# Kernel tuning notes

Hardware: AMD Instinct MI355X
Metric: run time of the kernel (lower is better)

## Reference

```python
import math
import jax
import jax.numpy as jnp
from jax import lax

D_MODEL = 1024
BATCH = 8
SEQ = 2048
DEPTH = 4

GRID_W = 64
CTX_LEN = 256
N_MIXERS = 4
N_MOD = 9
D_FF = 2816
ROPE_THETA = 10000.0
Q_BLOCK = 128
NEG_INF = -1e30
EPS = 1e-6

DA_HEAD_DIM = 64
DA_HEADS = D_MODEL // (2 * DA_HEAD_DIM)
GQA_HEAD_DIM = 64
GQA_HEADS = D_MODEL // GQA_HEAD_DIM
GQA_KV_HEADS = 4
GQA_GROUP = GQA_HEADS // GQA_KV_HEADS
MLA_HEADS = 16
MLA_Q_LORA = 256
MLA_KV_LORA = 128
MLA_NOPE = 64
MLA_ROPE = 32
MLA_V = 64
NA_HEAD_DIM = 64
NA_HEADS = D_MODEL // NA_HEAD_DIM
NA_WIN_ROWS = 8
NA_WIN_COLS = 16


def rms_norm(x, g):
    xf = x.astype(jnp.float32)
    y = xf * lax.rsqrt(jnp.mean(xf * xf, axis=-1, keepdims=True) + EPS)
    return (y * g.astype(jnp.float32)).astype(x.dtype)


def modulate(x, g, shift, scale):
    return rms_norm(x, g) * (1 + scale) + shift


def swiglu(h, w_in, w_out):
    gate, up = jnp.split(h @ w_in, 2, axis=-1)
    return (jax.nn.silu(gate) * up) @ w_out


def axial_rope(x, row, col):
    rd = x.shape[-1]
    half = rd // 2
    nf = half // 2
    inv_freq = ROPE_THETA ** (-jnp.arange(nf, dtype=jnp.float32) / nf)

    def rot(xh, pos):
        ang = pos.astype(jnp.float32)[:, None] * inv_freq
        shape = (ang.shape[0],) + (1,) * (x.ndim - 3) + (nf,)
        cos = jnp.cos(ang).reshape(shape).astype(x.dtype)
        sin = jnp.sin(ang).reshape(shape).astype(x.dtype)
        x1, x2 = jnp.split(xh, 2, axis=-1)
        return jnp.concatenate([x1 * cos - x2 * sin, x1 * sin + x2 * cos], axis=-1)

    return jnp.concatenate([rot(x[..., :half], row), rot(x[..., half:], col)], axis=-1)


def sweep_query_blocks(attend, q):
    b, l = q.shape[:2]
    nb = l // Q_BLOCK
    qb = jnp.moveaxis(q.reshape((b, nb, Q_BLOCK) + q.shape[2:]), 1, 0)
    out = lax.map(attend, qb)
    return jnp.moveaxis(out, 0, 1).reshape((b, l) + out.shape[3:])


def gqa_attend(q, k, v, scale):
    s = jnp.einsum("bqhgd,bkhd->bhgqk", q, k).astype(jnp.float32) * scale
    p = jax.nn.softmax(s, axis=-1).astype(v.dtype)
    return jnp.einsum("bhgqk,bkhd->bqhgd", p, v)


def _da_project(t, w_qkv):
    bt, lt, _ = t.shape
    q, k, v = jnp.split(t @ w_qkv, 3, axis=-1)
    q = q.reshape(bt, lt, DA_HEADS, 2, DA_HEAD_DIM)
    k = k.reshape(bt, lt, DA_HEADS, 2, DA_HEAD_DIM)
    v = v.reshape(bt, lt, DA_HEADS, 2 * DA_HEAD_DIM)
    return q, k, v


def _diff_attend(q, k, v, lam):
    s = jnp.einsum("bqhmd,bkhmd->bhmqk", q, k).astype(jnp.float32) * DA_HEAD_DIM ** -0.5
    p = jax.nn.softmax(s, axis=-1)
    p = (p[:, :, 0] - lam * p[:, :, 1]).astype(v.dtype)
    return jnp.einsum("bhqk,bkhe->bqhe", p, v)


def diff_attention(h, hc, w_qkv, lam_q1, lam_k1, lam_q2, lam_k2, subln_g, w_o, layer_idx, row, col, with_ctx):
    b, l, _ = h.shape
    lam_init = 0.8 - 0.6 * math.exp(-0.3 * layer_idx)
    lam = (jnp.exp(jnp.sum(lam_q1 * lam_k1).astype(jnp.float32))
           - jnp.exp(jnp.sum(lam_q2 * lam_k2).astype(jnp.float32)) + lam_init)
    q, k, v = _da_project(h, w_qkv)
    qc, kc, vc = _da_project(hc, w_qkv)
    q = axial_rope(q, row, col)
    k = axial_rope(k, row, col)
    k_all = jnp.concatenate([k, kc], axis=1)
    v_all = jnp.concatenate([v, vc], axis=1)

    def finish(o):
        o = rms_norm(o, subln_g) * (1 - lam_init)
        return o.reshape(o.shape[0], o.shape[1], -1) @ w_o

    y = finish(sweep_query_blocks(lambda qb: _diff_attend(qb, k_all, v_all, lam), q))
    yc = finish(_diff_attend(qc, kc, vc, lam)) if with_ctx else None
    return y, yc


def _gqa_project(t, w_qkv, q_norm_g, k_norm_g):
    bt, lt, _ = t.shape
    q, k, v = jnp.split(t @ w_qkv, [GQA_HEADS * GQA_HEAD_DIM, (GQA_HEADS + GQA_KV_HEADS) * GQA_HEAD_DIM], axis=-1)
    q = rms_norm(q.reshape(bt, lt, GQA_KV_HEADS, GQA_GROUP, GQA_HEAD_DIM), q_norm_g)
    k = rms_norm(k.reshape(bt, lt, GQA_KV_HEADS, GQA_HEAD_DIM), k_norm_g)
    v = v.reshape(bt, lt, GQA_KV_HEADS, GQA_HEAD_DIM)
    return q, k, v


def gqa_attention(h, hc, w_qkv, q_norm_g, k_norm_g, w_o, row, col, with_ctx):
    scale = GQA_HEAD_DIM ** -0.5
    q, k, v = _gqa_project(h, w_qkv, q_norm_g, k_norm_g)
    qc, kc, vc = _gqa_project(hc, w_qkv, q_norm_g, k_norm_g)
    q = axial_rope(q, row, col)
    k = axial_rope(k, row, col)
    k_all = jnp.concatenate([k, kc], axis=1)
    v_all = jnp.concatenate([v, vc], axis=1)
    o = sweep_query_blocks(lambda qb: gqa_attend(qb, k_all, v_all, scale), q)
    y = o.reshape(o.shape[0], o.shape[1], -1) @ w_o
    yc = None
    if with_ctx:
        oc = gqa_attend(qc, kc, vc, scale)
        yc = oc.reshape(oc.shape[0], oc.shape[1], -1) @ w_o
    return y, yc


def _mla_project(t, w_down, q_norm_g, kv_norm_g, w_uq, w_ukv, row, col):
    bt, lt, _ = t.shape
    cq, ckv, k_pe = jnp.split(t @ w_down, [MLA_Q_LORA, MLA_Q_LORA + MLA_KV_LORA], axis=-1)
    q = (rms_norm(cq, q_norm_g) @ w_uq).reshape(bt, lt, MLA_HEADS, MLA_NOPE + MLA_ROPE)
    kv = (rms_norm(ckv, kv_norm_g) @ w_ukv).reshape(bt, lt, MLA_HEADS, MLA_NOPE + MLA_V)
    q_nope, q_pe = jnp.split(q, [MLA_NOPE], axis=-1)
    k_nope, v = jnp.split(kv, [MLA_NOPE], axis=-1)
    k_pe = k_pe[:, :, None, :]
    if row is not None:
        q_pe = axial_rope(q_pe, row, col)
        k_pe = axial_rope(k_pe, row, col)
    q = jnp.concatenate([q_nope, q_pe], axis=-1)[:, :, :, None, :]
    k = jnp.concatenate([k_nope, jnp.broadcast_to(k_pe, (bt, lt, MLA_HEADS, MLA_ROPE))], axis=-1)
    return q, k, v


def mla_attention(h, hc, w_down, q_norm_g, kv_norm_g, w_uq, w_ukv, w_o, row, col, with_ctx):
    scale = (MLA_NOPE + MLA_ROPE) ** -0.5
    q, k, v = _mla_project(h, w_down, q_norm_g, kv_norm_g, w_uq, w_ukv, row, col)
    qc, kc, vc = _mla_project(hc, w_down, q_norm_g, kv_norm_g, w_uq, w_ukv, None, None)
    k_all = jnp.concatenate([k, kc], axis=1)
    v_all = jnp.concatenate([v, vc], axis=1)
    o = sweep_query_blocks(lambda qb: gqa_attend(qb, k_all, v_all, scale), q)
    y = o.reshape(o.shape[0], o.shape[1], -1) @ w_o
    yc = None
    if with_ctx:
        oc = gqa_attend(qc, kc, vc, scale)
        yc = oc.reshape(oc.shape[0], oc.shape[1], -1) @ w_o
    return y, yc


def _na_project(t, w_qkv):
    bt, lt, _ = t.shape
    q, k, v = jnp.split(t @ w_qkv, 3, axis=-1)
    shp = (bt, lt, NA_HEADS, NA_HEAD_DIM)
    return q.reshape(shp), k.reshape(shp), v.reshape(shp)


def neighbourhood_attention(h, hc, w_qkv, rpb, w_o, with_ctx):
    b, l, _ = h.shape
    rows = l // GRID_W
    wr = min(NA_WIN_ROWS, rows)
    scale = NA_HEAD_DIM ** -0.5
    q, k, v = _na_project(h, w_qkv)
    qc, kc, vc = _na_project(hc, w_qkv)
    q = q.reshape(b, rows, GRID_W, NA_HEADS, NA_HEAD_DIM)
    k = k.reshape(b, rows, GRID_W, NA_HEADS, NA_HEAD_DIM)
    v = v.reshape(b, rows, GRID_W, NA_HEADS, NA_HEAD_DIM)

    cols = jnp.arange(GRID_W)
    col_start = jnp.clip(cols - NA_WIN_COLS // 2, 0, GRID_W - NA_WIN_COLS)
    col_in = (cols[None, :] >= col_start[:, None]) & (cols[None, :] < col_start[:, None] + NA_WIN_COLS)
    col_idx = jnp.clip(cols[None, :] - cols[:, None] + NA_WIN_COLS - 1, 0, 2 * NA_WIN_COLS - 2)
    row_ids = jnp.arange(rows)
    row_start = jnp.clip(row_ids - wr // 2, 0, rows - wr)

    def attend_row(args):
        q_r, r, rs = args
        k_band = lax.dynamic_slice_in_dim(k, rs, wr, axis=1)
        v_band = lax.dynamic_slice_in_dim(v, rs, wr, axis=1)
        row_idx = rs + jnp.arange(wr) - r + (NA_WIN_ROWS - 1)
        bias = jnp.transpose(rpb[:, row_idx][:, :, col_idx], (0, 2, 1, 3)).astype(jnp.float32)
        s_nb = jnp.einsum("bqhd,bjkhd->bhqjk", q_r, k_band).astype(jnp.float32) * scale + bias
        s_nb = jnp.where(col_in[:, None, :], s_nb, NEG_INF).reshape(b, NA_HEADS, GRID_W, wr * GRID_W)
        s_cx = jnp.einsum("bqhd,bchd->bhqc", q_r, kc).astype(jnp.float32) * scale
        p = jax.nn.softmax(jnp.concatenate([s_nb, s_cx], axis=-1), axis=-1).astype(v.dtype)
        p_nb = p[..., :wr * GRID_W].reshape(b, NA_HEADS, GRID_W, wr, GRID_W)
        p_cx = p[..., wr * GRID_W:]
        return (jnp.einsum("bhqjk,bjkhd->bqhd", p_nb, v_band)
                + jnp.einsum("bhqc,bchd->bqhd", p_cx, vc))

    o = lax.map(attend_row, (jnp.moveaxis(q, 1, 0), row_ids, row_start))
    y = jnp.moveaxis(o, 0, 1).reshape(b, l, NA_HEADS * NA_HEAD_DIM) @ w_o
    yc = None
    if with_ctx:
        oc = gqa_attend(qc[:, :, :, None, :], kc, vc, scale)
        yc = oc.reshape(oc.shape[0], oc.shape[1], -1) @ w_o
    return y, yc


def setup_inputs(seed: int = 0) -> dict:
    key = jax.random.key(seed)
    keys = iter(jax.random.split(key, 32))
    f32 = jnp.float32
    D = D_MODEL

    def normal(shape, std):
        return jax.random.normal(next(keys), shape, f32) * std

    def gain(shape):
        return 1.0 + normal(shape, 0.05)

    n_a, n_b, n_c, n_d = [len(range(m, DEPTH, N_MIXERS)) for m in range(N_MIXERS)]
    da_width = DA_HEADS * 2 * DA_HEAD_DIM
    gqa_width = GQA_HEADS * GQA_HEAD_DIM
    na_width = NA_HEADS * NA_HEAD_DIM
    return {
        "x": normal((BATCH, SEQ, D), 1.0),
        "c": normal((BATCH, D), 1.0),
        "ctx": normal((BATCH, CTX_LEN, D), 1.0),
        "c_ctx": normal((D,), 1.0),
        "w_mod": normal((DEPTH, D, N_MOD * D), 0.5 * D ** -0.5),
        "b_mod": normal((DEPTH, N_MOD * D), 0.02),
        "norm_g": gain((DEPTH, 3, D)),
        "w_ffn_in": normal((DEPTH, 2, D, 2 * D_FF), D ** -0.5),
        "w_ffn_out": normal((DEPTH, 2, D_FF, D), D_FF ** -0.5),
        "da_w_qkv": normal((n_a, D, 3 * da_width), D ** -0.5),
        "da_lam_q1": normal((n_a, DA_HEAD_DIM), 0.1),
        "da_lam_k1": normal((n_a, DA_HEAD_DIM), 0.1),
        "da_lam_q2": normal((n_a, DA_HEAD_DIM), 0.1),
        "da_lam_k2": normal((n_a, DA_HEAD_DIM), 0.1),
        "da_subln_g": gain((n_a, 2 * DA_HEAD_DIM)),
# ... rest of the reference not shown
```

## Files before the change

kernel.hip:

```cpp
#include <hip/hip_runtime.h>
#include <hip/hip_cooperative_groups.h>
#include <cstdio>
#include <cstdint>
namespace cg = cooperative_groups;
namespace pg8 {
#define PG8_LAS __attribute__((address_space(3)))
typedef unsigned short bf16_t;
typedef short bf16x8 __attribute__((ext_vector_type(8)));
typedef float f32x4 __attribute__((ext_vector_type(4)));
typedef unsigned u32x4 __attribute__((ext_vector_type(4)));
constexpr int BM = 256, BK = 64, HALF = 128, HTB = HALF * BK * 2  , STAGE_BYTES = 8 * HTB, NXCD = 8, WGM = 8;

__host__ __device__ __forceinline__ int lds_byte(int r, int c) { const int st = (r >> 4) * 2 + (c >> 5), rr = r & 15, cc = c & 31, ob = rr * 64 + cc * 2; return st * 1024 + (ob ^ (((ob >> 9) & 1) << 5)); }
__host__ __device__ __forceinline__ void stage_rc(int b, int& R, int& C) { const int st = b / 1024, sb = b % 1024, swz = sb ^ (((sb >> 9) & 1) << 5); R = (st >> 1) * 16 + swz / 64; C = (st & 1) * 32 + (swz % 64) / 2; }
__host__ __device__ __forceinline__ int perm32(int rho) { const int n = rho >> 4, i = rho & 15; return 8 * (i >> 2) + 4 * n + (i & 3); }

struct Unit { int pm, pn; };
struct Gemm { const bf16_t* A; const bf16_t* Bt; int M, N, K; };

struct StaticOrder {
    int nM, nN, nwg, G, c;
    __host__ __device__ void init(int M, int N, int G_, int c_) { nM = M / BM; nN = N / BM; nwg = nM * nN; G = G_; c = c_; }
    __host__ __device__ bool next(int i, Unit& u) const {
        const long L = (long)i * G + c; if (L >= nwg) return false;
// ... 130 lines not shown

namespace pg8 {
typedef unsigned u32x2 __attribute__((ext_vector_type(2)));
__device__ __forceinline__ float silu_f(float g) { return g * __builtin_amdgcn_rcpf(1.0f + __builtin_amdgcn_exp2f(-1.4426950408889634f * g)); }
struct EpiSwiGLU {
    static constexpr bool PERM = true, AFTER_DRAIN = false;
    bf16_t* O; int ldc;
    __device__ __forceinline__ void operator()(const f32x4 (&acc)[2][2][4][2], const Unit& u, int wr, int wc, int fr, int fq) const {
        const int row0 = u.pm * BM + wr * 64 + fr, col0 = u.pn * HALF + wc * 32 + 8 * fq;
#pragma unroll
        for (int ai = 0; ai < 2; ++ai)
#pragma unroll
            for (int m = 0; m < 4; ++m) {
                bf16_t* p = O + (size_t)(row0 + ai * HALF + m * 16) * ldc + col0;
                const f32x4 g0 = acc[ai][0][m][0], g1 = acc[ai][0][m][1], u0 = acc[ai][1][m][0], u1 = acc[ai][1][m][1];
                u32x4 w;
                w.x = cvt_pk_bf16(silu_f(g0[0]) * u0[0], silu_f(g0[1]) * u0[1]);
                w.y = cvt_pk_bf16(silu_f(g0[2]) * u0[2], silu_f(g0[3]) * u0[3]);
                w.z = cvt_pk_bf16(silu_f(g1[0]) * u1[0], silu_f(g1[1]) * u1[1]);
                w.w = cvt_pk_bf16(silu_f(g1[2]) * u1[2], silu_f(g1[3]) * u1[3]);
                *(u32x4*)p = w;
            }
    }
};
struct EpiResid {
    static constexpr bool PERM = false, AFTER_DRAIN = false;
    float* X; const float* gate; float gs;
    __device__ __forceinline__ void operator()(const f32x4 (&acc)[2][2][4][2], const Unit& u, int wr, int wc, int fr, int fq) const {
        const int midx = (u.pm % 9 == 8) ? 8 : (u.pm / 9);
        const float* gp = gate + midx * 9216;
        const int row0 = u.pm * BM + wr * 64 + fr, col0 = u.pn * BM + wc * 32 + 4 * fq;
#pragma unroll
        for (int bj = 0; bj < 2; ++bj)
#pragma unroll
            for (int n = 0; n < 2; ++n) {
                const f32x4 gv = *(const f32x4*)(gp + col0 + bj * HALF + n * 16) * gs;
#pragma unroll
                for (int ai = 0; ai < 2; ++ai)
#pragma unroll
                    for (int m = 0; m < 4; ++m) {
                        float* p = X + (size_t)(row0 + ai * HALF + m * 16) * 1024 + col0 + bj * HALF + n * 16;
                        f32x4 x = *(const f32x4*)p; x += gv * acc[ai][bj][m][n]; *(f32x4*)p = x;
                    }
                asm volatile("" ::: "memory");
            }
    }
};
struct EpiStore {
    static constexpr bool PERM = true, AFTER_DRAIN = false;
    bf16_t* O; int ldc;
    __device__ __forceinline__ void operator()(const f32x4 (&acc)[2][2][4][2], const Unit& u, int wr, int wc, int fr, int fq) const {
        const int row0 = u.pm * BM + wr * 64 + fr, col0 = u.pn * BM + wc * 32 + 8 * fq;
#pragma unroll
        for (int ai = 0; ai < 2; ++ai)
#pragma unroll
            for (int m = 0; m < 4; ++m) {
                bf16_t* p = O + (size_t)(row0 + ai * HALF + m * 16) * ldc + col0;
#pragma unroll
                for (int bj = 0; bj < 2; ++bj) {
                    const f32x4 v0 = acc[ai][bj][m][0], v1 = acc[ai][bj][m][1];
                    u32x4 w; w.x = cvt_pk_bf16(v0[0], v0[1]); w.y = cvt_pk_bf16(v0[2], v0[3]); w.z = cvt_pk_bf16(v1[0], v1[1]); w.w = cvt_pk_bf16(v1[2], v1[3]);
                    *(u32x4*)(p + bj * HALF) = w;
                }
            }
    }
};
}

#define LAS __attribute__((address_space(3)))
typedef unsigned short bf16_t;
typedef short bf16x8 __attribute__((ext_vector_type(8)));
typedef short s16x4 __attribute__((ext_vector_type(4)));
typedef float f32x4 __attribute__((ext_vector_type(4)));
typedef float f32x16 __attribute__((ext_vector_type(16)));
typedef unsigned u32x4 __attribute__((ext_vector_type(4)));
typedef unsigned u32x2 __attribute__((ext_vector_type(2)));

constexpr int D = 1024, NB = 8, SEQ = 2048, CTX = 256, TPB = SEQ + CTX  , T = NB * TPB  ;
constexpr int DFF = 2816, NMOD = 9, MODW = NMOD * D  ;
constexpr float EPS = 1e-6f, LOG2E = 1.4426950408889634f;
constexpr int LDS_BYTES = 147456;

constexpr size_t al(size_t x) { return (x + 255) & ~(size_t)255; }
constexpr size_t WS_MOD = 0;
constexpr size_t WS_X = al(WS_MOD + (size_t)4 * 9 * MODW * 4);
constexpr size_t WS_H = al(WS_X + (size_t)T * D * 4);
constexpr size_t WS_ACT = al(WS_H + (size_t)T * D * 2);
constexpr size_t WS_QKV = al(WS_ACT + (size_t)T * DFF * 2);
constexpr size_t WS_O = al(WS_QKV + (size_t)T * 3072 * 2);
constexpr size_t WS_WIN = al(WS_O + (size_t)T * D * 2);
constexpr size_t WS_WOUT = al(WS_WIN + (size_t)8 * 5632 * 1024 * 2);
constexpr size_t WS_WA_QKV = al(WS_WOUT + (size_t)8 * 1024 * 2816 * 2);
constexpr size_t WS_WA_O = al(WS_WA_QKV + (size_t)3072 * 1024 * 2);
constexpr size_t WS_WB_QKV = al(WS_WA_O + (size_t)1024 * 1024 * 2);
constexpr size_t WS_WB_O = al(WS_WB_QKV + (size_t)1536 * 1024 * 2);
constexpr size_t WS_WC_DOWN = al(WS_WB_O + (size_t)1024 * 1024 * 2);
constexpr size_t WS_WC_UQ = al(WS_WC_DOWN + (size_t)512 * 1024 * 2);
constexpr size_t WS_WC_UKV = al(WS_WC_UQ + (size_t)1536 * 256 * 2);
constexpr size_t WS_WC_O = al(WS_WC_UKV + (size_t)2048 * 128 * 2);
constexpr size_t WS_WD_QKV = al(WS_WC_O + (size_t)1024 * 1024 * 2);
constexpr size_t WS_WD_O = al(WS_WD_QKV + (size_t)3072 * 1024 * 2);
constexpr size_t WS_END = al(WS_WD_O + (size_t)1024 * 1024 * 2);
constexpr size_t WS_QM = WS_QKV;
constexpr size_t WS_DOWN = al(WS_QM + (size_t)T * 1536 * 2);
constexpr size_t WS_CQN = al(WS_DOWN + (size_t)T * 512 * 2);
constexpr size_t WS_CKVN = al(WS_CQN + (size_t)T * 256 * 2);
constexpr size_t WS_KPE = al(WS_CKVN + (size_t)T * 128 * 2);
static_assert(WS_KPE + (size_t)T * 32 * 2 <= WS_O, "MLA buffers fit in the QKV region");
constexpr size_t WS_KVM = WS_ACT;
static_assert((size_t)T * 2048 * 2 <= (size_t)T * DFF * 2, "KVM fits in ACT");

struct Args { const float* in[30]; float* out; unsigned char* ws; };

__device__ __forceinline__ float wave_sum(float v) {
#pragma unroll
    for (int o = 1; o < 64; o <<= 1) v += __shfl_xor(v, o);
    return v;
}
__device__ __forceinline__ unsigned f2bf(float f) { unsigned u = __builtin_bit_cast(unsigned, f); return (u + 0x7fffu + ((u >> 16) & 1u)) >> 16; }
typedef float f32x2_t __attribute__((ext_vector_type(2))); typedef __bf16 bf16x2_t __attribute__((ext_vector_type(2)));
__device__ __forceinline__ unsigned pk2(float lo, float hi) { f32x2_t v = {lo, hi}; bf16x2_t r = __builtin_convertvector(v, bf16x2_t); return __builtin_bit_cast(unsigned, r); }
__device__ __forceinline__ float bf_lo(unsigned w) { return __builtin_bit_cast(float, w << 16); }
__device__ __forceinline__ float bf_hi(unsigned w) { return __builtin_bit_cast(float, w & 0xffff0000u); }
__device__ __forceinline__ void rope_cs(int pos, int j, float log2theta_over_nf, float& c, float& s) {
    const float inv = __builtin_amdgcn_exp2f(-(float)j * log2theta_over_nf);
    const float ang = (float)pos * inv;
    c = __cosf(ang); s = __sinf(ang);
}
constexpr float L2T = 13.287712379549449f;

__device__ __forceinline__ void transpose_item(const float* W, int K, int N, bf16_t* WT, int k0, int n0, int dst_row0, LAS float* scr, int lane) {
#pragma unroll 8
    for (int i = 0; i < 32; ++i) { const int kk = 2 * i + (lane >> 5); scr[kk * 33 + (lane & 31)] = W[(size_t)(k0 + kk) * N + n0 + (lane & 31)]; }
    asm volatile("s_waitcnt lgkmcnt(0)" ::: "memory");
    const int c = lane & 7;
#pragma unroll
    for (int j = 0; j < 4; ++j) { const int n = (lane >> 3) + 8 * j; const LAS float* s = scr + (8 * c) * 33 + n;
        u32x4 o; o.x = pk2(s[0 * 33], s[1 * 33]); o.y = pk2(s[2 * 33], s[3 * 33]); o.z = pk2(s[4 * 33], s[5 * 33]); o.w = pk2(s[6 * 33], s[7 * 33]);
        *(u32x4*)(WT + (size_t)(dst_row0 + n) * K + k0 + 8 * c) = o; }
    asm volatile("s_waitcnt lgkmcnt(0)" ::: "memory");
}
__device__ __forceinline__ void conv_item_plain(const float* W, int K, int N, bf16_t* WT, int item, LAS float* scr, int lane) {
    const int nblk = N / 32, kb = item / nblk, nb = item % nblk;
    transpose_item(W, K, N, WT, 64 * kb, 32 * nb, 32 * nb, scr, lane);
}

__device__ __forceinline__ void norm_phase(const float* X, const float* g, const float* modl, int shift_idx, int scale_idx, bf16_t* H, int gw, int ngw, int lane) {
    for (int row = gw; row < T; row += ngw) {
        const int b = row / TPB, t = row - b * TPB, midx = (t >= SEQ) ? 8 : b;
        const float* mp = modl + midx * MODW;
        const f32x4* xr = (const f32x4*)(X + (size_t)row * D) + lane;
        f32x4 v[4]; float ss = 0.f;
#pragma unroll
        for (int j = 0; j < 4; ++j) { v[j] = xr[64 * j]; ss += (v[j].x * v[j].x + v[j].y * v[j].y) + (v[j].z * v[j].z + v[j].w * v[j].w); }
        const float r = 1.0f / sqrtf(wave_sum(ss) * (1.0f / D) + EPS);
        u32x2* o8 = (u32x2*)(H + (size_t)row * D) + lane;
#pragma unroll
        for (int j = 0; j < 4; ++j) {
            const int col = 4 * (lane + 64 * j);
            const f32x4 gg = *(const f32x4*)(g + col), sc = *(const f32x4*)(mp + scale_idx * D + col), sh = *(const f32x4*)(mp + shift_idx * D + col);
            const f32x4 y = (v[j] * r * gg) * (sc + 1.0f) + sh;
            u32x2 w; w.x = pk2(y.x, y.y); w.y = pk2(y.z, y.w); o8[64 * j] = w;
        }
    }
}

template <int MODE> struct ACfg;
// ... 134 lines not shown
#pragma unroll
                for (int d = 0; d < NDB; ++d)
#pragma unroll
                    for (int r = 0; r < 16; ++r) o[d][r] *= alpha;
                bf16x8 pf[2][2];
#pragma unroll
                for (int kb = 0; kb < 2; ++kb)
#pragma unroll
                    for (int sl = 0; sl < 2; ++sl) {
                        u32x4 w;
                        w.x = pk2(s[kb][8 * sl + 0], s[kb][8 * sl + 1]); w.y = pk2(s[kb][8 * sl + 2], s[kb][8 * sl + 3]);
                        w.z = pk2(s[kb][8 * sl + 4], s[kb][8 * sl + 5]); w.w = pk2(s[kb][8 * sl + 6], s[kb][8 * sl + 7]);
                        pf[kb][sl] = __builtin_bit_cast(bf16x8, w);
                    }
#pragma unroll
                for (int d = 0; d < NDB; ++d) {
#pragma unroll
                    for (int kb = 0; kb < 2; ++kb)
#pragma unroll
                        for (int sl = 0; sl < 2; ++sl) {
                            const LAS unsigned char* vp = vb_ + (d * 32 + l31) * RSV + (kb * 32 + sl * 16 + hi * 4) * 2;
                            const s16x4 lo = *(const LAS s16x4*)vp, hi4 = *(const LAS s16x4*)(vp + 16);
                            const bf16x8 va = __builtin_shufflevector(lo, hi4, 0, 1, 2, 3, 4, 5, 6, 7);
                            o[d] = MFMA32(va, pf[kb][sl], o[d]);
                        }
                    if (NDB > 2) __builtin_amdgcn_sched_barrier(0);
                }
            }
            if (it + 1 < nt) ATT_WRITE(cur ^ 1);
            __syncthreads();
        }
        const float lt = l_run + __shfl_xor(l_run, 32);
        const float inv = 1.0f / lt;
        int lane_e = threadIdx.x & 63; asm volatile("" : "+v"(lane_e));
        const int hi_e = lane_e >> 5, l31_e = lane_e & 31;
        int qloc_e;
        if (MODE == 0) qloc_e = (wid & 3) * 32 + l31_e; else if (MODE == 1) qloc_e = (wid & 1) * 32 + l31_e; else qloc_e = wid * 32 + l31_e;
        bf16_t* op = P.o + (rb + qbase + qloc_e) * D + ocol;
        if (MODE != 0) {
#pragma unroll
            for (int d = 0; d < NDB; ++d)
#pragma unroll
                for (int g4 = 0; g4 < 4; ++g4) {
                    u32x2 w; w.x = pk2(o[d][4 * g4] * inv, o[d][4 * g4 + 1] * inv); w.y = pk2(o[d][4 * g4 + 2] * inv, o[d][4 * g4 + 3] * inv);
                    *(u32x2*)(op + d * 32 + 8 * g4 + 4 * hi_e) = w;
                }
        } else {
            LAS float* comb = (LAS float*)lds;
            if (wid >= 4) {
#pragma unroll
                for (int d = 0; d < NDB; ++d)
#pragma unroll
                    for (int r = 0; r < 16; ++r) comb[(((wid - 4) * 64 + d * 16 + r) * 64) + lane_e] = o[d][r] * inv;
            }
            __syncthreads();
            if (wid < 4) {
                float ss = 0.f;
#pragma unroll
                for (int d = 0; d < NDB; ++d) {
#pragma unroll
                    for (int r = 0; r < 16; ++r) { const float v = o[d][r] * inv - P.lam * comb[((wid * 64 + d * 16 + r) * 64) + lane_e]; o[d][r] = v; ss += v * v; }
                    __builtin_amdgcn_sched_barrier(0);
                }
                ss += __shfl_xor(ss, 32);
                const float rn = (1.0f / sqrtf(ss * (1.0f / 128.0f) + EPS)) * 0.8f;
#pragma unroll
                for (int d = 0; d < NDB; ++d)
#pragma unroll
                    for (int g4 = 0; g4 < 4; ++g4) {
                        const int dd = d * 32 + 8 * g4 + 4 * hi_e;
                        const f32x4 gg = *(const f32x4*)(P.subln + dd);
                        u32x2 w; w.x = pk2(o[d][4 * g4] * rn * gg.x, o[d][4 * g4 + 1] * rn * gg.y); w.y = pk2(o[d][4 * g4 + 2] * rn * gg.z, o[d][4 * g4 + 3] * rn * gg.w);
                        *(u32x2*)(op + dd) = w;
                        __builtin_amdgcn_sched_barrier(0);
                    }
            }
            __syncthreads();
        }
#undef ATT_LOAD
#undef ATT_WRITE
    }
}

#ifndef MEGA
#define MEGA 1
#endif
#define CAS __attribute__((address_space(4)))
#define GET_ARGS const CAS Args* ap_ = (const CAS Args*)__builtin_amdgcn_kernarg_segment_ptr(); asm volatile("" : "+s"(ap_)); const CAS Args& a = *ap_
struct Ids { int tid, lane, wid, G, bx, vcu, gw, ngw, gt, ngt; };
__device__ __forceinline__ Ids make_ids() {
    Ids I; { int t_ = threadIdx.x; asm volatile("" : "+v"(t_)); I.tid = t_; } I.lane = I.tid & 63; I.wid = __builtin_amdgcn_readfirstlane(I.tid >> 6);
    { int g_ = gridDim.x, b_ = blockIdx.x; asm volatile("" : "+s"(g_), "+s"(b_)); I.G = g_; I.bx = b_; } I.vcu = (I.G % 8 == 0) ? (I.bx % 8) * (I.G / 8) + I.bx / 8 : I.bx;
    I.gw = I.bx * 8 + I.wid; I.ngw = I.G * 8; I.gt = I.bx * 512 + I.tid; I.ngt = I.G * 512; return I;
}

__device__ __forceinline__ void ph_prologue(LAS unsigned char* lds) { GET_ARGS;
    const Ids I = make_ids(); const int tid = I.tid, lane = I.lane, wid = I.wid, G = I.G, bx = I.bx;
    unsigned char* ws = a.ws;
    float* MOD = (float*)(ws + WS_MOD); float* X = (float*)(ws + WS_X);
    bf16_t* WIN = (bf16_t*)(ws + WS_WIN); bf16_t* WOUT = (bf16_t*)(ws + WS_WOUT);
    LAS float* S = (LAS float*)lds;
    LAS float* RED = (LAS float*)(lds + 36864);
    for (int i = tid; i < 9 * D; i += 512) { const int r = i >> 10, k = i & 1023; const float v = (r < 8) ? a.in[1][r * D + k] : a.in[3][k]; S[i] = v / (1.0f + __expf(-v)); }
    __syncthreads();
    for (int item = bx; item < 4 * 72; item += G) {
        const int layer = item / 72, cb = (item % 72) * 128;
        const float* w = a.in[4] + (size_t)layer * D * MODW + cb + 2 * lane;
        float acc[9][2];
#pragma unroll
        for (int r = 0; r < 9; ++r) { acc[r][0] = 0.f; acc[r][1] = 0.f; }
        const int kbeg = wid * 128;
#pragma unroll 4
        for (int k = kbeg; k < kbeg + 128; ++k) {
            const float2 wv = *(const float2*)(w + (size_t)k * MODW);
#pragma unroll
            for (int r = 0; r < 9; ++r) { const float sv = S[r * D + k]; acc[r][0] += sv * wv.x; acc[r][1] += sv * wv.y; }
        }
#pragma unroll
        for (int r = 0; r < 9; ++r) { RED[(wid * 9 + r) * 128 + 2 * lane] = acc[r][0]; RED[(wid * 9 + r) * 128 + 2 * lane + 1] = acc[r][1]; }
        __syncthreads();
        for (int i = tid; i < 9 * 128; i += 512) { const int r = i >> 7, cc = i & 127; float s = a.in[5][layer * MODW + cb + cc];
#pragma unroll
            for (int w8 = 0; w8 < 8; ++w8) s += RED[(w8 * 9 + r) * 128 + cc];
            MOD[(size_t)(layer * 9 + r) * MODW + cb + cc] = s; }
        __syncthreads();
    }
    for (int i = I.gt; i < T * (D / 4); i += I.ngt) {
        const int row = i >> 8, c4 = i & 255; const int b = row / TPB, t = row - b * TPB;
        const f32x4* src = (t < SEQ) ? (const f32x4*)(a.in[0] + ((size_t)(b * SEQ + t)) * D) : (const f32x4*)(a.in[2] + ((size_t)(b * CTX + (t - SEQ))) * D);
        ((f32x4*)(X + (size_t)row * D))[c4] = src[c4];
    }
    LAS float* scr = (LAS float*)(lds + 73728 + wid * 8704);
    constexpr int I_IN = (D / 64) * (2 * DFF / 32)  , I_OUT = (DFF / 64) * (D / 32)  ;
    constexpr int I_QKV3 = 16 * 96, I_O = 16 * 32, I_QKVB = 16 * 48, I_DOWN = 16 * 13, I_UQ = 4 * 48, I_UKV = 2 * 64;
    constexpr int NITEMS = 8 * I_IN + 8 * I_OUT + 2 * I_QKV3 + 4 * I_O + I_QKVB + I_DOWN + I_UQ + I_UKV;
    for (int it = I.gw; it < NITEMS; it += I.ngw) {
        int r = it;
        if (r < 8 * I_IN) { const int q = r / I_IN, item = r % I_IN; const int nblk = 2 * DFF / 32, kb = item / nblk, nb = item % nblk; const int n0 = 32 * nb;
            const int j = (n0 < DFF) ? n0 : n0 - DFF; const int dst = (j / 128) * 256 + (j % 128) + ((n0 < DFF) ? 0 : 128);
            transpose_item(a.in[7] + (size_t)q * D * 2 * DFF, D, 2 * DFF, WIN + (size_t)q * 2 * DFF * D, 64 * kb, n0, dst, scr, lane); continue; }
        r -= 8 * I_IN;
        if (r < 8 * I_OUT) { const int q = r / I_OUT, item = r % I_OUT; conv_item_plain(a.in[8] + (size_t)q * DFF * D, DFF, D, WOUT + (size_t)q * D * DFF, item, scr, lane); continue; }
        r -= 8 * I_OUT;
        if (r < I_QKV3) { conv_item_plain(a.in[9], D, 3072, (bf16_t*)(ws + WS_WA_QKV), r, scr, lane); continue; } r -= I_QKV3;
        if (r < I_O) { conv_item_plain(a.in[15], D, D, (bf16_t*)(ws + WS_WA_O), r, scr, lane); continue; } r -= I_O;
        if (r < I_QKVB) { conv_item_plain(a.in[16], D, 1536, (bf16_t*)(ws + WS_WB_QKV), r, scr, lane); continue; } r -= I_QKVB;
        if (r < I_O) { conv_item_plain(a.in[19], D, D, (bf16_t*)(ws + WS_WB_O), r, scr, lane); continue; } r -= I_O;
        if (r < I_DOWN) { conv_item_plain(a.in[20], D, 416, (bf16_t*)(ws + WS_WC_DOWN), r, scr, lane); continue; } r -= I_DOWN;
        if (r < I_UQ) { conv_item_plain(a.in[23], 256, 1536, (bf16_t*)(ws + WS_WC_UQ), r, scr, lane); continue; } r -= I_UQ;
        if (r < I_UKV) { conv_item_plain(a.in[24], 128, 2048, (bf16_t*)(ws + WS_WC_UKV), r, scr, lane); continue; } r -= I_UKV;
        if (r < I_O) { conv_item_plain(a.in[25], D, D, (bf16_t*)(ws + WS_WC_O), r, scr, lane); continue; } r -= I_O;
        if (r < I_QKV3) { conv_item_plain(a.in[26], D, 3072, (bf16_t*)(ws + WS_WD_QKV), r, scr, lane); continue; } r -= I_QKV3;
        conv_item_plain(a.in[28], D, D, (bf16_t*)(ws + WS_WD_O), r, scr, lane);
    }
    { u32x4* z = (u32x4*)((bf16_t*)(ws + WS_WC_DOWN) + (size_t)416 * D); for (int i = I.gt; i < 96 * D / 8; i += I.ngt) z[i] = (u32x4){0u, 0u, 0u, 0u}; }
}

__device__ __forceinline__ void ph_norm(int layer, int which) { GET_ARGS;
    const Ids I = make_ids();
    const float* modl = (const float*)(a.ws + WS_MOD) + (size_t)layer * 9 * MODW;
    norm_phase((const float*)(a.ws + WS_X), a.in[6] + (layer * 3 + which) * D, modl, which * 3, which * 3 + 1, (bf16_t*)(a.ws + WS_H), I.gw, I.ngw, I.lane);
}
__device__ __forceinline__ void ph_ffn1(LAS unsigned char* lds, int layer, int half) { GET_ARGS;
    pg8::Gemm g{(const bf16_t*)(a.ws + WS_H), (const bf16_t*)(a.ws + WS_WIN) + (size_t)(layer * 2 + half) * 2 * DFF * D, T, 2 * DFF, D};
    const Ids I = make_ids(); pg8::StaticOrder S; S.init(T, 2 * DFF, I.G, I.bx);
    pg8::EpiSwiGLU E{(bf16_t*)(a.ws + WS_ACT), DFF};
    pg8::gemm_phase<pg8::EpiSwiGLU, pg8::StaticOrder, true, true>(lds, g, S, E);
}
__device__ __forceinline__ void ph_resid(LAS unsigned char* lds, int layer, int half, int kind) { GET_ARGS;
    const float* modl = (const float*)(a.ws + WS_MOD) + (size_t)layer * 9 * MODW;
    pg8::Gemm g; const float* gate; float gs;
    if (kind == 0) { g = pg8::Gemm{(const bf16_t*)(a.ws + WS_ACT), (const bf16_t*)(a.ws + WS_WOUT) + (size_t)(layer * 2 + half) * D * DFF, T, D, DFF}; gate = modl + (half * 6 + 2) * D; gs = 0.5f; }
    else { const size_t wo = (layer == 0) ? WS_WA_O : (layer == 1) ? WS_WB_O : (layer == 2) ? WS_WC_O : WS_WD_O;
        g = pg8::Gemm{(const bf16_t*)(a.ws + WS_O), (const bf16_t*)(a.ws + wo), T, D, D}; gate = modl + 5 * D; gs = 1.0f; }
    const Ids I = make_ids(); pg8::StaticOrder S; S.init(T, D, I.G, I.bx);
    pg8::EpiResid E{(float*)(a.ws + WS_X), gate, gs};
    pg8::gemm_phase<pg8::EpiResid, pg8::StaticOrder, true, true>(lds, g, S, E);
}
__device__ __forceinline__ void ph_proj(LAS unsigned char* lds, int layer, int step) { GET_ARGS;
    unsigned char* ws = a.ws; const bf16_t* H = (const bf16_t*)(ws + WS_H); bf16_t* QKV = (bf16_t*)(ws + WS_QKV);
    pg8::Gemm gd[2]; bf16_t* outp[2]; int ldo[2]; int ng = 1;
    if (layer == 0) { gd[0] = pg8::Gemm{H, (const bf16_t*)(ws + WS_WA_QKV), T, 3072, D}; outp[0] = QKV; ldo[0] = 3072; }
    else if (layer == 1) { gd[0] = pg8::Gemm{H, (const bf16_t*)(ws + WS_WB_QKV), T, 1536, D}; outp[0] = QKV; ldo[0] = 1536; }
    else if (layer == 3) { gd[0] = pg8::Gemm{H, (const bf16_t*)(ws + WS_WD_QKV), T, 3072, D}; outp[0] = QKV; ldo[0] = 3072; }
    else if (step == 0) { gd[0] = pg8::Gemm{H, (const bf16_t*)(ws + WS_WC_DOWN), T, 512, D}; outp[0] = (bf16_t*)(ws + WS_DOWN); ldo[0] = 512; }
    else { gd[0] = pg8::Gemm{(const bf16_t*)(ws + WS_CQN), (const bf16_t*)(ws + WS_WC_UQ), T, 1536, 256}; outp[0] = (bf16_t*)(ws + WS_QM); ldo[0] = 1536;
           gd[1] = pg8::Gemm{(const bf16_t*)(ws + WS_CKVN), (const bf16_t*)(ws + WS_WC_UKV), T, 2048, 128}; outp[1] = (bf16_t*)(ws + WS_KVM); ldo[1] = 2048; ng = 2; }
    if (ng == 1) { gd[1] = gd[0]; outp[1] = outp[0]; ldo[1] = ldo[0]; }
    const pg8::Gemm g0 = gd[0], g1 = gd[1]; bf16_t* const o0 = outp[0]; bf16_t* const o1 = outp[1]; const int l0 = ldo[0], l1 = ldo[1];
    for (int gi = 0; gi < ng; ++gi) {
        pg8::Gemm gg; gg.A = gi ? g1.A : g0.A; gg.Bt = gi ? g1.Bt : g0.Bt; gg.M = T; gg.N = gi ? g1.N : g0.N; gg.K = gi ? g1.K : g0.K;
        const Ids I = make_ids(); pg8::StaticOrder S; S.init(T, gg.N, I.G, I.bx);
        pg8::EpiStore E{gi ? o1 : o0, gi ? l1 : l0};
        pg8::gemm_phase<pg8::EpiStore, pg8::StaticOrder, true, true>(lds, gg, S, E);
    }
}
template <int LS> __device__ __forceinline__ void ph_post() { GET_ARGS;
    const Ids I = make_ids(); const int lane = I.lane; unsigned char* ws = a.ws; bf16_t* QKV = (bf16_t*)(ws + WS_QKV);
    if (LS == 0) {
        for (int i = I.gt; i < NB * SEQ * 256; i += I.ngt) {
            const int e = i & 7, vec = (i >> 3) & 31, lrow = i >> 8; const int b = lrow >> 11, t = lrow & 2047;
            const int hf = e >> 2, jq = e & 3, pos = hf ? (t & 63) : (t >> 6);
            bf16_t* p1 = QKV + ((size_t)b * TPB + t) * 3072 + vec * 64 + hf * 32 + 4 * jq;
            const u32x2 w1 = *(const u32x2*)p1, w2 = *(const u32x2*)(p1 + 16);
            const float x1[4] = {bf_lo(w1.x), bf_hi(w1.x), bf_lo(w1.y), bf_hi(w1.y)}, x2[4] = {bf_lo(w2.x), bf_hi(w2.x), bf_lo(w2.y), bf_hi(w2.y)};
            float o1[4], o2[4];
#pragma unroll
            for (int q = 0; q < 4; ++q) { float c, s; rope_cs(pos, 4 * jq + q, L2T / 16.0f, c, s); o1[q] = x1[q] * c - x2[q] * s; o2[q] = x1[q] * s + x2[q] * c; }
            u32x2 r1, r2; r1.x = pk2(o1[0], o1[1]); r1.y = pk2(o1[2], o1[3]); r2.x = pk2(o2[0], o2[1]); r2.y = pk2(o2[2], o2[3]);
            *(u32x2*)p1 = r1; *(u32x2*)(p1 + 16) = r2;
        }
    } else if (LS == 2) {
        for (int i = I.gt; i < T * 20 * 8; i += I.ngt) {
            const int e = i & 7, rest = i >> 3, vec = rest % 20, row = rest / 20; const int b = row / TPB, t = row - b * TPB;
            const int hf = e >> 2, jq = e & 3, pos = hf ? (t & 63) : (t >> 6);
// ... 24 lines not shown
        bf16_t* CQN = (bf16_t*)(ws + WS_CQN); bf16_t* CKVN = (bf16_t*)(ws + WS_CKVN); bf16_t* KPE = (bf16_t*)(ws + WS_KPE);
        for (int row = I.gw; row < T; row += I.ngw) {
            const int b = row / TPB, t = row - b * TPB;
            const bf16_t* dr = DOWN + (size_t)row * 512;
            const u32x2 wq = *(const u32x2*)(dr + 4 * lane);
            const float q4[4] = {bf_lo(wq.x), bf_hi(wq.x), bf_lo(wq.y), bf_hi(wq.y)};
            const float rq = 1.0f / sqrtf(wave_sum(q4[0] * q4[0] + q4[1] * q4[1] + q4[2] * q4[2] + q4[3] * q4[3]) * (1.0f / 256.0f) + EPS);
            const f32x4 gq = *(const f32x4*)(a.in[21] + 4 * lane);
            u32x2 oq; oq.x = pk2(q4[0] * rq * gq.x, q4[1] * rq * gq.y); oq.y = pk2(q4[2] * rq * gq.z, q4[3] * rq * gq.w);
            *(u32x2*)(CQN + (size_t)row * 256 + 4 * lane) = oq;
            const unsigned wk = *(const unsigned*)(dr + 256 + 2 * lane);
            const float k0 = bf_lo(wk), k1 = bf_hi(wk);
            const float rk = 1.0f / sqrtf(wave_sum(k0 * k0 + k1 * k1) * (1.0f / 128.0f) + EPS);
            *(unsigned*)(CKVN + (size_t)row * 128 + 2 * lane) = pk2(k0 * rk * a.in[22][2 * lane], k1 * rk * a.in[22][2 * lane + 1]);
            if (lane < 4) {
                const int hf = lane >> 1, jq = lane & 1, pos = hf ? (t & 63) : (t >> 6);
                const bf16_t* p1 = dr + 384 + hf * 16 + 4 * jq;
                const u32x2 w1 = *(const u32x2*)p1, w2 = *(const u32x2*)(p1 + 8);
                const float x1[4] = {bf_lo(w1.x), bf_hi(w1.x), bf_lo(w1.y), bf_hi(w1.y)}, x2[4] = {bf_lo(w2.x), bf_hi(w2.x), bf_lo(w2.y), bf_hi(w2.y)};
                float o1[4], o2[4];
#pragma unroll
                for (int q = 0; q < 4; ++q) { float c = 1.f, s = 0.f; if (t < SEQ) rope_cs(pos, 4 * jq + q, L2T / 8.0f, c, s); o1[q] = x1[q] * c - x2[q] * s; o2[q] = x1[q] * s + x2[q] * c; }
                u32x2 r1, r2; r1.x = pk2(o1[0], o1[1]); r1.y = pk2(o1[2], o1[3]); r2.x = pk2(o2[0], o2[1]); r2.y = pk2(o2[2], o2[3]);
                bf16_t* po = KPE + (size_t)row * 32 + hf * 16 + 4 * jq;
                *(u32x2*)po = r1; *(u32x2*)(po + 8) = r2;
            }
        }
    } else if (LS == 5) {
        bf16_t* QM = (bf16_t*)(ws + WS_QM);
        for (int i = I.gt; i < NB * SEQ * 64; i += I.ngt) {
            const int e = i & 3, h = (i >> 2) & 15, lrow = i >> 6; const int b = lrow >> 11, t = lrow & 2047;
            const int hf = e >> 1, jq = e & 1, pos = hf ? (t & 63) : (t >> 6);
            bf16_t* p1 = QM + ((size_t)b * TPB + t) * 1536 + h * 96 + 64 + hf * 16 + 4 * jq;
            const u32x2 w1 = *(const u32x2*)p1, w2 = *(const u32x2*)(p1 + 8);
            const float x1[4] = {bf_lo(w1.x), bf_hi(w1.x), bf_lo(w1.y), bf_hi(w1.y)}, x2[4] = {bf_lo(w2.x), bf_hi(w2.x), bf_lo(w2.y), bf_hi(w2.y)};
            float o1[4], o2[4];
#pragma unroll
            for (int q = 0; q < 4; ++q) { float c, s; rope_cs(pos, 4 * jq + q, L2T / 8.0f, c, s); o1[q] = x1[q] * c - x2[q] * s; o2[q] = x1[q] * s + x2[q] * c; }
            u32x2 r1, r2; r1.x = pk2(o1[0], o1[1]); r1.y = pk2(o1[2], o1[3]); r2.x = pk2(o2[0], o2[1]); r2.y = pk2(o2[2], o2[3]);
            *(u32x2*)p1 = r1; *(u32x2*)(p1 + 8) = r2;
        }
    }
}
template <int L> __device__ __forceinline__ void ph_attn(LAS unsigned char* lds) { GET_ARGS;
    const Ids I = make_ids(); unsigned char* ws = a.ws; const bf16_t* QKV = (const bf16_t*)(ws + WS_QKV); bf16_t* OB = (bf16_t*)(ws + WS_O);
    if (L == 0) {
        float s1 = 0.f, s2 = 0.f;
        for (int i = 0; i < 64; ++i) { s1 += a.in[10][i] * a.in[11][i]; s2 += a.in[12][i] * a.in[13][i]; }
        const float lam = __expf(s1) - __expf(s2) + 0.2f;
        AttnP P{QKV, QKV, nullptr, QKV, OB, 3072, 3072, 3072, nullptr, lam, a.in[14], 0.125f * LOG2E};
        attn_phase<0>(lds, P, I.vcu, I.G);
    } else if (L == 1) {
        AttnP P{QKV, QKV, nullptr, QKV, OB, 1536, 1536, 1536, nullptr, 0.f, nullptr, 0.125f * LOG2E};
        attn_phase<1>(lds, P, I.vcu, I.G);
    } else if (L == 2) {
        AttnP P{(const bf16_t*)(ws + WS_QM), (const bf16_t*)(ws + WS_KVM), (const bf16_t*)(ws + WS_KPE), (const bf16_t*)(ws + WS_KVM), OB, 1536, 2048, 2048, nullptr, 0.f, nullptr, 0.10206207261596575f * LOG2E};
        attn_phase<2>(lds, P, I.vcu, I.G);
    } else {
        AttnP P{QKV, QKV, nullptr, QKV, OB, 3072, 3072, 3072, a.in[27], 0.f, nullptr, 0.125f * LOG2E};
        attn_phase<3>(lds, P, I.vcu, I.G);
    }
}
__device__ __forceinline__ void ph_final() { GET_ARGS;
    const Ids I = make_ids(); const int lane = I.lane; const float* X = (const float*)(a.ws + WS_X);
    for (int lrow = I.gw; lrow < NB * SEQ; lrow += I.ngw) {
        const int b = lrow >> 11, t = lrow & 2047;
        const f32x4* xr = (const f32x4*)(X + ((size_t)b * TPB + t) * D) + lane;
        f32x4 v[4]; float ss = 0.f;
#pragma unroll
        for (int j = 0; j < 4; ++j) { v[j] = xr[64 * j]; ss += (v[j].x * v[j].x + v[j].y * v[j].y) + (v[j].z * v[j].z + v[j].w * v[j].w); }
        const float r = 1.0f / sqrtf(wave_sum(ss) * (1.0f / D) + EPS);
        f32x4* orow = (f32x4*)(a.out + (size_t)lrow * D) + lane;
#pragma unroll
        for (int j = 0; j < 4; ++j) { const f32x4 gg = *(const f32x4*)(a.in[29] + 4 * (lane + 64 * j)); orow[64 * j] = v[j] * r * gg; }
    }
}

#define DYN_LDS extern __shared__ __attribute__((aligned(16))) unsigned char lds_raw[]; LAS unsigned char* lds = (LAS unsigned char*)lds_raw

#if MEGA
__global__ void __launch_bounds__(512, 2) mega_fwd(Args a) {
    DYN_LDS;
    cg::grid_group grid = cg::this_grid();
    ph_prologue(lds);
    grid.sync();
    for (int layer = 0; layer < 4; ++layer) {
        for (int half = 0; half < 2; ++half) {
            ph_norm(layer, half * 2); grid.sync();
            ph_ffn1(lds, layer, half); grid.sync();
            ph_resid(lds, layer, half, 0); grid.sync();
            if (half == 1) break;
            ph_norm(layer, 1); grid.sync();
            ph_proj(lds, layer, 0); grid.sync();
            if (layer == 0) { ph_post<0>(); grid.sync(); ph_attn<0>(lds); }
            else if (layer == 1) { ph_post<2>(); grid.sync(); ph_attn<1>(lds); }
            else if (layer == 2) { ph_post<4>(); grid.sync(); ph_proj(lds, layer, 1); grid.sync(); ph_post<5>(); grid.sync(); ph_attn<2>(lds); }
            else { ph_attn<3>(lds); }
            grid.sync();
            ph_resid(lds, layer, 0, 1); grid.sync();
        }
    }
    ph_final();
}
#else
__global__ void __launch_bounds__(512, 2) k_pro(Args a) { DYN_LDS; ph_prologue(lds); }
__global__ void __launch_bounds__(512, 2) k_norm(Args a, int layer, int which) { ph_norm(layer, which); }
__global__ void __launch_bounds__(512, 2) k_ffn1(Args a, int layer, int half) { DYN_LDS; ph_ffn1(lds, layer, half); }
__global__ void __launch_bounds__(512, 2) k_resid(Args a, int layer, int half, int kind) { DYN_LDS; ph_resid(lds, layer, half, kind); }
__global__ void __launch_bounds__(512, 2) k_proj(Args a, int layer, int step) { DYN_LDS; ph_proj(lds, layer, step); }
template <int LS> __global__ void __launch_bounds__(512, 2) k_post(Args a) { ph_post<LS>(); }
template <int L> __global__ void __launch_bounds__(512, 2) k_attn(Args a) { DYN_LDS; ph_attn<L>(lds); }
__global__ void __launch_bounds__(512, 2) k_final(Args a) { ph_final(); }
#endif

extern "C" void kernel_launch(void* const* d_in, const int* in_sizes, int n_in, void* d_out, int out_size, void* d_ws, size_t ws_size, hipStream_t stream) {
    static int grid = 0;
    if (grid == 0) {
        if (n_in != 30 || ws_size < WS_END) { fprintf(stderr, "kernel_launch: bad inputs n_in %d ws %zu need %zu\n", n_in, ws_size, (size_t)WS_END); grid = -1; return; }
        int dev = 0, cus = 0;
        (void)hipGetDevice(&dev);
        (void)hipDeviceGetAttribute(&cus, hipDeviceAttributeMultiprocessorCount, dev);
#if MEGA
        int per_cu = 0;
        if (hipFuncSetAttribute((const void*)mega_fwd, hipFuncAttributeMaxDynamicSharedMemorySize, LDS_BYTES) != hipSuccess) fprintf(stderr, "kernel_launch: hipFuncSetAttribute failed\n");
        if (hipOccupancyMaxActiveBlocksPerMultiprocessor(&per_cu, (const void*)mega_fwd, 512, LDS_BYTES) != hipSuccess || per_cu < 1) { fprintf(stderr, "kernel_launch: occupancy query gave %d\n", per_cu); per_cu = 1; }
        (void)hipGetLastError();
        grid = cus * per_cu;
#else
        (void)hipFuncSetAttribute((const void*)k_pro, hipFuncAttributeMaxDynamicSharedMemorySize, LDS_BYTES);
        (void)hipFuncSetAttribute((const void*)k_ffn1, hipFuncAttributeMaxDynamicSharedMemorySize, LDS_BYTES);
        (void)hipFuncSetAttribute((const void*)k_resid, hipFuncAttributeMaxDynamicSharedMemorySize, LDS_BYTES);
        (void)hipFuncSetAttribute((const void*)k_proj, hipFuncAttributeMaxDynamicSharedMemorySize, LDS_BYTES);
        (void)hipFuncSetAttribute((const void*)k_attn<0>, hipFuncAttributeMaxDynamicSharedMemorySize, LDS_BYTES);
        (void)hipFuncSetAttribute((const void*)k_attn<1>, hipFuncAttributeMaxDynamicSharedMemorySize, LDS_BYTES);
        (void)hipFuncSetAttribute((const void*)k_attn<2>, hipFuncAttributeMaxDynamicSharedMemorySize, LDS_BYTES);
        (void)hipFuncSetAttribute((const void*)k_attn<3>, hipFuncAttributeMaxDynamicSharedMemorySize, LDS_BYTES);
        (void)hipGetLastError();
        grid = cus;
#endif
        if (grid <= 0) grid = 256;
    }
    if (grid < 0) return;
    Args a{};
    for (int i = 0; i < 30; ++i) a.in[i] = (const float*)d_in[i];
    a.out = (float*)d_out; a.ws = (unsigned char*)d_ws;
#if MEGA
    void* args[] = {&a};
    hipError_t e = hipLaunchCooperativeKernel((const void*)mega_fwd, dim3(grid), dim3(512), args, LDS_BYTES, stream);
    if (e != hipSuccess) fprintf(stderr, "kernel_launch: cooperative launch failed: %s (grid %d)\n", hipGetErrorString(e), grid);
#else
    const dim3 g(grid), b(512);
    hipLaunchKernelGGL(k_pro, g, b, LDS_BYTES, stream, a);
    for (int layer = 0; layer < 4; ++layer) {
        for (int half = 0; half < 2; ++half) {
            hipLaunchKernelGGL(k_norm, g, b, 0, stream, a, layer, half * 2);
            hipLaunchKernelGGL(k_ffn1, g, b, LDS_BYTES, stream, a, layer, half);
            hipLaunchKernelGGL(k_resid, g, b, LDS_BYTES, stream, a, layer, half, 0);
            if (half == 1) break;
            hipLaunchKernelGGL(k_norm, g, b, 0, stream, a, layer, 1);
            hipLaunchKernelGGL(k_proj, g, b, LDS_BYTES, stream, a, layer, 0);
            if (layer == 0) { hipLaunchKernelGGL(k_post<0>, g, b, 0, stream, a); hipLaunchKernelGGL(k_attn<0>, g, b, LDS_BYTES, stream, a); }
            else if (layer == 1) { hipLaunchKernelGGL(k_post<2>, g, b, 0, stream, a); hipLaunchKernelGGL(k_attn<1>, g, b, LDS_BYTES, stream, a); }
            else if (layer == 2) { hipLaunchKernelGGL(k_post<4>, g, b, 0, stream, a); hipLaunchKernelGGL(k_proj, g, b, LDS_BYTES, stream, a, layer, 1);
                                   hipLaunchKernelGGL(k_post<5>, g, b, 0, stream, a); hipLaunchKernelGGL(k_attn<2>, g, b, LDS_BYTES, stream, a); }
            else { hipLaunchKernelGGL(k_attn<3>, g, b, LDS_BYTES, stream, a); }
            hipLaunchKernelGGL(k_resid, g, b, LDS_BYTES, stream, a, layer, 0, 1);
        }
    }
    hipLaunchKernelGGL(k_final, g, b, 0, stream, a);
#endif
}
```

Measured before the change: 6.281 ms.

## Replace cooperative grid.sync with hierarchical per-XCD atomic barrier

```diff
diff --git a/kernel.hip b/kernel.hip
--- a/kernel.hip
+++ b/kernel.hip
@@ -236,7 +236,8 @@
 constexpr int LDS_BYTES = 147456;
 
 constexpr size_t al(size_t x) { return (x + 255) & ~(size_t)255; }
-constexpr size_t WS_MOD = 0;
+constexpr size_t WS_CTL = 0;
+constexpr size_t WS_MOD = 16384;
 constexpr size_t WS_X = al(WS_MOD + (size_t)4 * 9 * MODW * 4);
 constexpr size_t WS_H = al(WS_X + (size_t)T * D * 4);
 constexpr size_t WS_ACT = al(WS_H + (size_t)T * D * 2);
@@ -537,6 +538,74 @@
     }
 }
 
+#define XB_TMO      128
+#define XB_XCNT(j)  (256  + 64 * (j))
+#define XB_XSUB(j)  (1280 + 64 * (j))
+#define XB_XGEN(j)  (2304 + 64 * (j))
+#define XB_TOP      3328
+#define XB_TOPGEN   3392
+#define XCD_BAR_WORDS 3456
+#define XB_SPIN_CAP (1u << 18)
+
+__device__ __forceinline__ unsigned xb_ld(unsigned* p)              { return __hip_atomic_load(p, __ATOMIC_RELAXED, __HIP_MEMORY_SCOPE_AGENT); }
+__device__ __forceinline__ unsigned xb_add(unsigned* p, unsigned v) { return __hip_atomic_fetch_add(p, v, __ATOMIC_RELAXED, __HIP_MEMORY_SCOPE_AGENT); }
+__device__ __forceinline__ unsigned xb_xcc_id() { return (unsigned)__builtin_amdgcn_s_getreg((3 << 11) | 20) & 0xFu; }
+#define XB_SPIN(cond, bar) do { unsigned _sp = 0; while (cond) { __builtin_amdgcn_s_sleep(1); \
+    if ((++_sp & 255u) == 0u) { if (xb_ld(&(bar)[XB_TMO])) break; if (_sp > XB_SPIN_CAP) { atomicAdd(&(bar)[XB_TMO], 1u); break; } } } } while (0)
+
+struct XcdBarrier {
+    unsigned* bar; unsigned x;
+    volatile LAS unsigned* st;
+};
+
+__device__ __forceinline__ XcdBarrier xcd_barrier_post(unsigned* bar, volatile LAS unsigned* st) {
+    XcdBarrier b; b.bar = bar; b.x = xb_xcc_id(); b.st = st;
+    if (threadIdx.x == 0) (void)xb_add(&bar[XB_XCNT(b.x)], 1u);
+    return b;
+}
+__device__ __forceinline__ void xcd_barrier_complete(unsigned* bar, unsigned x, unsigned& nloc, unsigned& nx) {
+    const unsigned G = gridDim.x * gridDim.y * gridDim.z;
+    unsigned sum, cnt, mine, sp = 0u;
+    for (;;) {
+        sum = 0u; cnt = 0u; mine = 0u;
+#pragma unroll
+        for (unsigned j = 0; j < 16; ++j) { const unsigned c = xb_ld(&bar[XB_XCNT(j)]); sum += c; cnt += (c > 0u) ? 1u : 0u; mine = (j == x) ? c : mine; }
+        if (sum == G) break;
+        __builtin_amdgcn_s_sleep(1);
+        if ((++sp & 255u) == 0u) { if (xb_ld(&bar[XB_TMO])) break; if (sp > XB_SPIN_CAP) { atomicAdd(&bar[XB_TMO], 1u); break; } }
+    }
+    nloc = mine > 0u ? mine : 1u; nx = cnt > 0u ? cnt : 1u;
+}
+
+__device__ __forceinline__ void xcd_barrier(const XcdBarrier& b) {
+    asm volatile("s_waitcnt vmcnt(0)" ::: "memory");
+    __syncthreads();
+    if (threadIdx.x == 0) {
+        unsigned* bar = b.bar;
+        __builtin_amdgcn_s_waitcnt(0);
+        unsigned nloc = b.st[0], nx = b.st[1];
+        if (nloc == 0u) { xcd_barrier_complete(bar, b.x, nloc, nx); b.st[0] = nloc; b.st[1] = nx; }
+        const unsigned old = xb_add(&bar[XB_XSUB(b.x)], 1u);
+        const unsigned gen = old / nloc;
+        if (old + 1u == (gen + 1u) * nloc) {
+            __builtin_amdgcn_fence(__ATOMIC_RELEASE, "agent");
+            asm volatile("s_waitcnt vmcnt(0)" ::: "memory");
+            const unsigned og = xb_add(&bar[XB_TOP], 1u);
+            const unsigned tg = og / nx;
+            if (og + 1u == (tg + 1u) * nx) xb_add(&bar[XB_TOPGEN], 1u);
+            else XB_SPIN(xb_ld(&bar[XB_TOPGEN]) == tg, bar);
+            __builtin_amdgcn_fence(__ATOMIC_ACQUIRE, "agent");
+            xb_add(&bar[XB_XGEN(b.x)], 1u);
+            asm volatile("s_waitcnt vmcnt(0)" ::: "memory");
+        } else {
+            XB_SPIN(xb_ld(&bar[XB_XGEN(b.x)]) == gen, bar);
+            __builtin_amdgcn_fence(__ATOMIC_ACQUIRE, "agent");
+            asm volatile("s_waitcnt vmcnt(0)" ::: "memory");
+        }
+    }
+    __syncthreads();
+}
+
 #ifndef MEGA
 #define MEGA 1
 #endif
@@ -585,7 +654,7 @@
         const f32x4* src = (t < SEQ) ? (const f32x4*)(a.in[0] + ((size_t)(b * SEQ + t)) * D) : (const f32x4*)(a.in[2] + ((size_t)(b * CTX + (t - SEQ))) * D);
         ((f32x4*)(X + (size_t)row * D))[c4] = src[c4];
     }
-    LAS float* scr = (LAS float*)(lds + 73728 + wid * 8704);
+    LAS float* scr = (LAS float*)(lds + wid * 8704);
     constexpr int I_IN = (D / 64) * (2 * DFF / 32)  , I_OUT = (DFF / 64) * (D / 32)  ;
     constexpr int I_QKV3 = 16 * 96, I_O = 16 * 32, I_QKVB = 16 * 48, I_DOWN = 16 * 13, I_UQ = 4 * 48, I_UKV = 2 * 64;
     constexpr int NITEMS = 8 * I_IN + 8 * I_OUT + 2 * I_QKV3 + 4 * I_O + I_QKVB + I_DOWN + I_UQ + I_UKV;
@@ -776,22 +845,28 @@
 __global__ void __launch_bounds__(512, 2) mega_fwd(Args a) {
     DYN_LDS;
     cg::grid_group grid = cg::this_grid();
+    volatile LAS unsigned* misc = (volatile LAS unsigned*)(lds + 131072 + 320);
+    if (threadIdx.x < 32) misc[threadIdx.x] = 0u;
+    __syncthreads();
+    unsigned* barw; { GET_ARGS; barw = (unsigned*)(a.ws + WS_CTL); }
+    const XcdBarrier bar = xcd_barrier_post(barw, misc + 8);
+#define GSYNC() xcd_barrier(bar)
     ph_prologue(lds);
     grid.sync();
     for (int layer = 0; layer < 4; ++layer) {
         for (int half = 0; half < 2; ++half) {
-            ph_norm(layer, half * 2); grid.sync();
-            ph_ffn1(lds, layer, half); grid.sync();
-            ph_resid(lds, layer, half, 0); grid.sync();
+            ph_norm(layer, half * 2); GSYNC();
+            ph_ffn1(lds, layer, half); GSYNC();
+            ph_resid(lds, layer, half, 0); GSYNC();
             if (half == 1) break;
-            ph_norm(layer, 1); grid.sync();
-            ph_proj(lds, layer, 0); grid.sync();
-            if (layer == 0) { ph_post<0>(); grid.sync(); ph_attn<0>(lds); }
-            else if (layer == 1) { ph_post<2>(); grid.sync(); ph_attn<1>(lds); }
-            else if (layer == 2) { ph_post<4>(); grid.sync(); ph_proj(lds, layer, 1); grid.sync(); ph_post<5>(); grid.sync(); ph_attn<2>(lds); }
+            ph_norm(layer, 1); GSYNC();
+            ph_proj(lds, layer, 0); GSYNC();
+            if (layer == 0) { ph_post<0>(); GSYNC(); ph_attn<0>(lds); }
+            else if (layer == 1) { ph_post<2>(); GSYNC(); ph_attn<1>(lds); }
+            else if (layer == 2) { ph_post<4>(); GSYNC(); ph_proj(lds, layer, 1); GSYNC(); ph_post<5>(); GSYNC(); ph_attn<2>(lds); }
             else { ph_attn<3>(lds); }
-            grid.sync();
-            ph_resid(lds, layer, 0, 1); grid.sync();
+            GSYNC();
+            ph_resid(lds, layer, 0, 1); GSYNC();
         }
     }
     ph_final();
@@ -839,6 +914,7 @@
     for (int i = 0; i < 30; ++i) a.in[i] = (const float*)d_in[i];
     a.out = (float*)d_out; a.ws = (unsigned char*)d_ws;
 #if MEGA
+    (void)hipMemsetAsync((char*)d_ws + WS_CTL, 0, 16384, stream);
     void* args[] = {&a};
     hipError_t e = hipLaunchCooperativeKernel((const void*)mega_fwd, dim3(grid), dim3(512), args, LDS_BYTES, stream);
     if (e != hipSuccess) fprintf(stderr, "kernel_launch: cooperative launch failed: %s (grid %d)\n", hipGetErrorString(e), grid);
```

After: 5.425 ms. 1.16x faster.
